# Performance work log

Hardware: AMD Instinct MI355X
Metric: run time of the kernel (lower is better)

## Reference

```python
import jax, jax.numpy as jnp
from jax import lax
import numpy as np

D_MODEL = 2048
BATCH = 4
SEQ = 2048
DEPTH = 2

HEAD_DIM = 128
N_MIX_HEADS = D_MODEL // HEAD_DIM
A_HEADS = N_MIX_HEADS // 4
B_HEADS = (N_MIX_HEADS - A_HEADS) // 2
C_HEADS = N_MIX_HEADS - A_HEADS - B_HEADS
C_KV_HEADS = 2
A_KEY_DIM = 128
A_CHUNK = 16
DILATED_PATTERNS = ((128, 1), (512, 4), (2048, 16))
C_WINDOW = 128
BLOCK = 128
ROPE_THETA = 500000.0
ROPE_DIM = HEAD_DIM // 4
D_FF = 5632
CONV_WIDTH = 3
LN_EPS = 1e-5
ALPHA = (2 * DEPTH) ** 0.25
BETA = (8 * DEPTH) ** -0.25

A_KEY_WIDTH = A_HEADS * A_KEY_DIM
A_WIDTH = A_HEADS * HEAD_DIM
B_WIDTH = B_HEADS * HEAD_DIM
C_WIDTH = C_HEADS * HEAD_DIM
C_KV_WIDTH = C_KV_HEADS * HEAD_DIM
MIX_WIDTH = A_WIDTH + B_WIDTH + C_WIDTH
PROJ_SIZES = (A_KEY_WIDTH, A_KEY_WIDTH, A_WIDTH, A_WIDTH,
              B_WIDTH, B_WIDTH, B_WIDTH,
              C_WIDTH, C_KV_WIDTH, C_KV_WIDTH)
VALUE_BLOCKS = (2, 6, 9)


def layer_norm(x, g, b):
    xf = x.astype(jnp.float32)
    mu = jnp.mean(xf, -1, keepdims=True)
    var = jnp.mean(jnp.square(xf - mu), -1, keepdims=True)
    return ((xf - mu) * lax.rsqrt(var + LN_EPS) * g.astype(jnp.float32) + b.astype(jnp.float32)).astype(x.dtype)


def rms_norm(x, g):
    xf = x.astype(jnp.float32)
    return xf * lax.rsqrt(jnp.mean(jnp.square(xf), -1, keepdims=True) + LN_EPS) * g.astype(jnp.float32)


def rope_tables(seq):
    inv = ROPE_THETA ** (-jnp.arange(0, ROPE_DIM, 2, dtype=jnp.float32) / ROPE_DIM)
    ang = jnp.arange(seq, dtype=jnp.float32)[:, None] * inv[None, :]
    return jnp.cos(ang), jnp.sin(ang)


def partial_rope(x, cos, sin):
    half = ROPE_DIM // 2
    xr = x[..., :ROPE_DIM].astype(jnp.float32)
    x1, x2 = xr[..., :half], xr[..., half:]
    rot = jnp.concatenate([x1 * cos - x2 * sin, x2 * cos + x1 * sin], -1)
    return jnp.concatenate([rot.astype(x.dtype), x[..., ROPE_DIM:]], -1)


def banded_attention(q, k, v, max_lag, sink=None):
    b, h, L, dh = q.shape
    nb = -(-L // BLOCK)
    pad = nb * BLOCK - L
    padw = ((0, 0), (0, 0), (0, pad), (0, 0))
    qb = jnp.pad(q, padw).reshape(b, h, nb, BLOCK, dh)
    kb = jnp.pad(k, padw).reshape(b, h, nb, BLOCK, dh)
    vb = jnp.pad(v, padw).reshape(b, h, nb, BLOCK, dh)
    shift = ((0, 0), (0, 0), (1, 0), (0, 0), (0, 0))
    kk = jnp.concatenate([jnp.pad(kb, shift)[:, :, :-1], kb], axis=3)
    vv = jnp.concatenate([jnp.pad(vb, shift)[:, :, :-1], vb], axis=3)
    s = jnp.einsum('bhnqd,bhnkd->bhnqk', qb, kk, preferred_element_type=jnp.float32) * (dh ** -0.5)
    r = jnp.arange(BLOCK)[:, None]
    c = jnp.arange(2 * BLOCK)[None, :]
    lag = BLOCK + r - c
    kpos = (jnp.arange(nb)[:, None, None] - 1) * BLOCK + c[None]
    valid = ((lag >= 0) & (lag <= max_lag))[None] & (kpos >= 0)
    s = jnp.where(valid, s, -jnp.inf)
    m = jnp.max(s, -1)
    if sink is not None:
        sk = sink.astype(jnp.float32)[None, :, None, None]
        m = jnp.maximum(m, sk)
    e = jnp.exp(s - m[..., None])
    denom = jnp.sum(e, -1)
    if sink is not None:
        denom = denom + jnp.exp(sk - m)
    out = jnp.einsum('bhnqk,bhnkd->bhnqd', e, vv.astype(jnp.float32)) / denom[..., None]
    lse = m + jnp.log(denom)
    out = out.reshape(b, h, nb * BLOCK, dh)[:, :, :L].astype(q.dtype)
    return out, lse.reshape(b, h, nb * BLOCK)[:, :, :L]


def dilated_attention(q, k, v):
    b, h, S, dh = q.shape
    outs, lses = [], []
    for window, dil in DILATED_PATTERNS:
        L = S // dil
        def split(t):
            return t.reshape(b, h, L, dil, dh).transpose(0, 1, 3, 2, 4).reshape(b, h * dil, L, dh)
        o, lse = banded_attention(split(q), split(k), split(v), window // dil)
        outs.append(o.reshape(b, h, dil, L, dh).transpose(0, 1, 3, 2, 4).reshape(b, h, S, dh))
        lses.append(lse.reshape(b, h, dil, L).transpose(0, 1, 3, 2).reshape(b, h, S))
    w = jax.nn.softmax(jnp.stack(lses, 0), axis=0)
    out = jnp.einsum('pbhs,pbhsd->bhsd', w, jnp.stack(outs, 0).astype(jnp.float32))
    return out.astype(q.dtype)


def hgrn2(q, f_logit, i, g, lb, norm_w):
    b, S, _ = q.shape
    n = S // A_CHUNK
    def chunks(t, dim):
        return t.astype(jnp.float32).reshape(b, n, A_CHUNK, A_HEADS, dim).transpose(0, 3, 1, 2, 4)
    qc = jax.nn.silu(chunks(q, A_KEY_DIM))
    fg = lb.astype(jnp.float32).reshape(A_HEADS, 1, 1, A_KEY_DIM) + \
        (1.0 - lb.astype(jnp.float32).reshape(A_HEADS, 1, 1, A_KEY_DIM)) * jax.nn.sigmoid(chunks(f_logit, A_KEY_DIM))
    kc = 1.0 - fg
    vc = chunks(i, HEAD_DIM)
    bcum = jnp.cumsum(jnp.log(fg), axis=3)
    causal = jnp.tril(jnp.ones((A_CHUNK, A_CHUNK), dtype=bool))
    diff = bcum[:, :, :, :, None, :] - bcum[:, :, :, None, :, :]
    decay = jnp.exp(jnp.where(causal[:, :, None], diff, -jnp.inf))
    att = jnp.einsum('bhnik,bhnjk,bhnijk->bhnij', qc, kc, decay)
    o_intra = jnp.einsum('bhnij,bhnjv->bhniv', att, vc)
    blast = bcum[:, :, :, -1:, :]
    upd = jnp.einsum('bhnck,bhncv->bhnkv', kc * jnp.exp(blast - bcum), vc)
    cdec = jnp.exp(blast[:, :, :, 0, :])
    def step(state, inp):
        dec, u = inp
        return dec[..., None] * state + u, state
    s0 = jnp.zeros((b, A_HEADS, A_KEY_DIM, HEAD_DIM), jnp.float32)
    _, s_prev = lax.scan(step, s0, (jnp.moveaxis(cdec, 2, 0), jnp.moveaxis(upd, 2, 0)))
    s_prev = jnp.moveaxis(s_prev, 0, 2)
    o_inter = jnp.einsum('bhnck,bhnkv->bhncv', qc * jnp.exp(bcum), s_prev)
    o = (o_intra + o_inter).transpose(0, 2, 3, 1, 4).reshape(b, S, A_HEADS, HEAD_DIM)
    o = rms_norm(o, norm_w).reshape(b, S, A_WIDTH)
    return (o * jax.nn.silu(g.astype(jnp.float32))).astype(q.dtype)


def mixer_sublayer(x, w_in, lb, a_norm_w, c_sink, w_out, cos, sin):
    b, S, _ = x.shape
    proj = x @ w_in
    idx = [int(t) for t in np.cumsum(PROJ_SIZES)[:-1]]
    qA, fA, iA, gA, qB, kB, vB, qC, kC, vC = jnp.split(proj, idx, axis=-1)
    def heads(t, nh):
        return t.reshape(b, S, nh, HEAD_DIM).transpose(0, 2, 1, 3)
    def merge(t):
        return t.transpose(0, 2, 1, 3).reshape(b, S, -1)
    oA = hgrn2(qA, fA, iA, gA, lb, a_norm_w)
    oB = dilated_attention(partial_rope(heads(qB, B_HEADS), cos, sin),
                           partial_rope(heads(kB, B_HEADS), cos, sin), heads(vB, B_HEADS))
    rep = C_HEADS // C_KV_HEADS
    kCh = jnp.repeat(partial_rope(heads(kC, C_KV_HEADS), cos, sin), rep, axis=1)
    vCh = jnp.repeat(heads(vC, C_KV_HEADS), rep, axis=1)
    oC, _ = banded_attention(partial_rope(heads(qC, C_HEADS), cos, sin), kCh, vCh, C_WINDOW - 1, c_sink)
    mixed = jnp.concatenate([oA, merge(oB), merge(oC)], axis=-1)
    return mixed @ w_out


def conv_ffn(x, w_gate, w_up, conv_w, conv_b, w_down):
    S = x.shape[1]
    g = x @ w_gate
    u = x @ w_up
    gp = jnp.pad(g, ((0, 0), (CONV_WIDTH - 1, 0), (0, 0)))
    gc = conv_b
    for j in range(CONV_WIDTH):
        gc = gc + conv_w[j] * gp[:, j:j + S]
    return (jax.nn.silu(gc) * u) @ w_down


def setup_inputs(seed: int = 0) -> dict:
    key = jax.random.key(seed)
    ks = jax.random.split(key, 24)
    f32 = jnp.float32
    x = jax.random.normal(ks[0], (BATCH, SEQ, D_MODEL), f32)
    blocks = []
    for j, size in enumerate(PROJ_SIZES):
        w = jax.random.normal(ks[1 + j], (DEPTH, D_MODEL, size), f32) * D_MODEL ** -0.5
        if j in VALUE_BLOCKS:
            w = w * BETA
        blocks.append(w)
    w_in = jnp.concatenate(blocks, axis=-1)
    lb_logits = jax.random.normal(ks[11], (DEPTH, A_KEY_WIDTH), f32)
    a_norm_w = 1.0 + 0.02 * jax.random.normal(ks[12], (DEPTH, HEAD_DIM), f32)
    c_sinks = jax.random.normal(ks[13], (DEPTH, C_HEADS), f32)
    w_out = jax.random.normal(ks[14], (DEPTH, MIX_WIDTH, D_MODEL), f32) * (MIX_WIDTH ** -0.5) * BETA
    ln1_g = 1.0 + 0.02 * jax.random.normal(ks[15], (DEPTH, D_MODEL), f32)
    ln1_b = 0.02 * jax.random.normal(ks[16], (DEPTH, D_MODEL), f32)
    w_gate = jax.random.normal(ks[17], (DEPTH, D_MODEL, D_FF), f32) * D_MODEL ** -0.5
    w_up = jax.random.normal(ks[18], (DEPTH, D_MODEL, D_FF), f32) * (D_MODEL ** -0.5) * BETA
    conv_w = jax.random.normal(ks[19], (DEPTH, CONV_WIDTH, D_FF), f32) * CONV_WIDTH ** -0.5
    conv_b = 0.02 * jax.random.normal(ks[20], (DEPTH, D_FF), f32)
    w_down = jax.random.normal(ks[21], (DEPTH, D_FF, D_MODEL), f32) * (D_FF ** -0.5) * BETA
    ln2_g = 1.0 + 0.02 * jax.random.normal(ks[22], (DEPTH, D_MODEL), f32)
    ln2_b = 0.02 * jax.random.normal(ks[23], (DEPTH, D_MODEL), f32)
    return {"x": x, "w_in": w_in, "lb_logits": lb_logits, "a_norm_w": a_norm_w, "c_sinks": c_sinks,
            "w_out": w_out, "ln1_g": ln1_g, "ln1_b": ln1_b, "w_gate": w_gate, "w_up": w_up,
            "conv_w": conv_w, "conv_b": conv_b, "w_down": w_down, "ln2_g": ln2_g, "ln2_b": ln2_b}


def reference(x, w_in, lb_logits, a_norm_w, c_sinks, w_out, ln1_g, ln1_b, w_gate, w_up,
              conv_w, conv_b, w_down, ln2_g, ln2_b):
    cos, sin = rope_tables(x.shape[1])
    lbs = jnp.cumsum(jax.nn.softmax(lb_logits.astype(jnp.float32), axis=0), axis=0)
    lbs = lbs - lbs[0]
    for l in range(DEPTH):
        y = mixer_sublayer(x, w_in[l], lbs[l], a_norm_w[l], c_sinks[l], w_out[l], cos, sin)
        x = layer_norm(ALPHA * x + y, ln1_g[l], ln1_b[l])
        y = conv_ffn(x, w_gate[l], w_up[l], conv_w[l], conv_b[l], w_down[l])
        x = layer_norm(ALPHA * x + y, ln2_g[l], ln2_b[l])
    return x
```

## Files before the change

kernel.hip:

```cpp
#include <hip/hip_runtime.h>
#include <hip/hip_cooperative_groups.h>
#include <cstdio>
#include <cstdint>
namespace cg = cooperative_groups;
namespace pg8 {
#define PG8_LAS __attribute__((address_space(3)))
typedef unsigned short bf16_t;
typedef short bf16x8 __attribute__((ext_vector_type(8)));
typedef float f32x4 __attribute__((ext_vector_type(4)));
typedef unsigned u32x4 __attribute__((ext_vector_type(4)));
constexpr int BM = 256, BK = 64, HALF = 128, HTB = HALF * BK * 2  , STAGE_BYTES = 8 * HTB, NXCD = 8, WGM = 8;

__host__ __device__ __forceinline__ int lds_byte(int r, int c) { const int st = (r >> 4) * 2 + (c >> 5), rr = r & 15, cc = c & 31, ob = rr * 64 + cc * 2; return st * 1024 + (ob ^ (((ob >> 9) & 1) << 5)); }
__host__ __device__ __forceinline__ void stage_rc(int b, int& R, int& C) { const int st = b / 1024, sb = b % 1024, swz = sb ^ (((sb >> 9) & 1) << 5); R = (st >> 1) * 16 + swz / 64; C = (st & 1) * 32 + (swz % 64) / 2; }
__host__ __device__ __forceinline__ int perm32(int rho) { const int n = rho >> 4, i = rho & 15; return 8 * (i >> 2) + 4 * n + (i & 3); }

struct Unit { int pm, pn; };

struct StaticOrder {
    int nM, nN, nwg, G, c;
    __host__ __device__ void init(int M, int N, int G_, int c_) { nM = M / BM; nN = N / BM; nwg = nM * nN; G = G_; c = c_; }
    __host__ __device__ bool next(int i, Unit& u) const {
        const long L = (long)i * G + c; if (L >= nwg) return false;
        int wgid = (int)L; { const int q = nwg / NXCD, r = nwg % NXCD, xcd = wgid % NXCD, off = wgid / NXCD; wgid = (xcd < r ? xcd * (q + 1) : r * (q + 1) + (xcd - r) * q) + off; }
// ... 226 lines not shown
typedef float f32x4 __attribute__((ext_vector_type(4)));
typedef unsigned u32x4 __attribute__((ext_vector_type(4)));
typedef unsigned u32x2 __attribute__((ext_vector_type(2)));
constexpr int M_TOK = 8192, SEQ = 2048, DM = 2048, INW = 5632, FF = 5632, GUW = 11264;
constexpr float ALPHA = 1.4142135623730951f, LN_EPS = 1e-5f;
constexpr size_t MiB = 1u << 20;
constexpr size_t WS_ROPE = 64 * 1024, WS_LBS = 320 * 1024;
constexpr size_t WS_WIN = 1 * MiB, WS_WOUT = 23 * MiB, WS_WGU = 31 * MiB, WS_WDN = 75 * MiB;
constexpr size_t WS_XB = 97 * MiB, WS_XRES = 129 * MiB, WS_R = 193 * MiB;
constexpr size_t WS_PROJ = WS_R, WS_MIXED = WS_R + 88 * MiB, WS_OBP = WS_R + 120 * MiB, WS_OA = WS_R + 156 * MiB, WS_LSE = WS_R + 172 * MiB;
constexpr size_t WS_GU = WS_R;
constexpr size_t WS_QT = WS_R + 173 * MiB, WS_KH = WS_R + 181 * MiB, WS_KT = WS_R + 189 * MiB, WS_EB = WS_R + 197 * MiB;
constexpr size_t WS_END = 448 * MiB;
constexpr int LDS_BYTES = 141312 + 1024;
constexpr int NWAVES = 8, NTHR = 512;

__device__ __forceinline__ float bf2f(unsigned short v) { return __uint_as_float((unsigned)v << 16); }
__device__ __forceinline__ unsigned f2bf(float f) { unsigned u = __float_as_uint(f); return (u + 0x7fffu + ((u >> 16) & 1u)) >> 16; }
__device__ __forceinline__ unsigned pk2(float lo, float hi) { return pg8::cvt_pk_bf16(lo, hi); }
__device__ __forceinline__ float wave_sum(float v) {
#pragma unroll
    for (int o = 1; o < 64; o <<= 1) v += __shfl_xor(v, o);
    return v;
}
#define LDS_WAIT() asm volatile("s_waitcnt lgkmcnt(0)" ::: "memory")

__device__ __forceinline__ void transpose_item(const float* W, int K, int N, bf16_t* WT, int k0, int n0, int new_n0, int lane) {
    typedef float f32x2 __attribute__((ext_vector_type(2)));
    const float* src = W + (size_t)k0 * N + n0 + 2 * lane;
    bf16_t* d0 = WT + (size_t)(new_n0 + 2 * lane) * K + k0; bf16_t* d1 = d0 + K;
#pragma unroll
    for (int hb = 0; hb < 2; ++hb) {
        f32x2 v[32];
#pragma unroll
        for (int i = 0; i < 32; ++i) v[i] = __builtin_nontemporal_load((const f32x2*)(src + (size_t)(32 * hb + i) * N));
#pragma unroll
        for (int q = 0; q < 4; ++q) { u32x4 a, c;
            a.x = pk2(v[8 * q][0], v[8 * q + 1][0]); a.y = pk2(v[8 * q + 2][0], v[8 * q + 3][0]); a.z = pk2(v[8 * q + 4][0], v[8 * q + 5][0]); a.w = pk2(v[8 * q + 6][0], v[8 * q + 7][0]);
            c.x = pk2(v[8 * q][1], v[8 * q + 1][1]); c.y = pk2(v[8 * q + 2][1], v[8 * q + 3][1]); c.z = pk2(v[8 * q + 4][1], v[8 * q + 5][1]); c.w = pk2(v[8 * q + 6][1], v[8 * q + 7][1]);
            *(u32x4*)(d0 + 32 * hb + 8 * q) = a; *(u32x4*)(d1 + 32 * hb + 8 * q) = c; }
    }
}

struct Ptrs {
    const float* in[15]; float* out; unsigned char* ws;
};

__device__ __forceinline__ void convert_weights(const Ptrs& P, int l, int gw, int NGW, int lane) {
    constexpr int I_IN = 32 * 44, I_OUT = 32 * 16, I_G = 32 * 44, I_D = 88 * 16;
    constexpr int NITEMS = I_IN + I_OUT + 2 * I_G + I_D;
    bf16_t* Win_t = (bf16_t*)(P.ws + WS_WIN); bf16_t* Wout_t = (bf16_t*)(P.ws + WS_WOUT); bf16_t* Wgu_t = (bf16_t*)(P.ws + WS_WGU); bf16_t* Wdn_t = (bf16_t*)(P.ws + WS_WDN);
    const float* w_in = P.in[1] + (size_t)l * DM * INW; const float* w_out = P.in[5] + (size_t)l * DM * DM;
    const float* w_gate = P.in[8] + (size_t)l * DM * FF; const float* w_up = P.in[9] + (size_t)l * DM * FF; const float* w_down = P.in[12] + (size_t)l * FF * DM;
    for (int it = gw; it < NITEMS; it += NGW) {
        int r = it;
        if (r < I_IN) { const int kb = r / 44, nb = r % 44, n0 = 128 * nb; const int nn = (nb < 8) ? ((nb & 3) * 256 + (nb >> 2) * 128) : n0;
            transpose_item(w_in, DM, INW, Win_t, 64 * kb, n0, nn, lane); continue; } r -= I_IN;
        if (r < I_OUT) { transpose_item(w_out, DM, DM, Wout_t, 64 * (r / 16), 128 * (r % 16), 128 * (r % 16), lane); continue; } r -= I_OUT;
        if (r < I_G) { transpose_item(w_gate, DM, FF, Wgu_t, 64 * (r / 44), 128 * (r % 44), 128 * (r % 44), lane); continue; } r -= I_G;
        if (r < I_G) { transpose_item(w_up, DM, FF, Wgu_t, 64 * (r / 44), 128 * (r % 44), FF + 128 * (r % 44), lane); continue; } r -= I_G;
        transpose_item(w_down, FF, DM, Wdn_t, 64 * (r / 16), 128 * (r % 16), 128 * (r % 16), lane);
    }
}

__device__ __forceinline__ void ln_row(const float* zrow, const float* gam, const float* bet, float* out_f, bf16_t* out_b, int lane) {
    f32x4 v[8]; float s = 0.f;
#pragma unroll
    for (int j = 0; j < 8; ++j) { v[j] = *(const f32x4*)(zrow + 4 * lane + 256 * j); s += (v[j][0] + v[j][1]) + (v[j][2] + v[j][3]); }
    const float mean = wave_sum(s) * (1.f / 2048.f); float s2 = 0.f;
#pragma unroll
    for (int j = 0; j < 8; ++j) { v[j] = v[j] - mean; s2 += (v[j][0] * v[j][0] + v[j][1] * v[j][1]) + (v[j][2] * v[j][2] + v[j][3] * v[j][3]); }
    const float rstd = 1.f / sqrtf(wave_sum(s2) * (1.f / 2048.f) + LN_EPS);
#pragma unroll
    for (int j = 0; j < 8; ++j) { const f32x4 gg = *(const f32x4*)(gam + 4 * lane + 256 * j), bb = *(const f32x4*)(bet + 4 * lane + 256 * j);
        const f32x4 o = v[j] * rstd * gg + bb;
        if (out_f) *(f32x4*)(out_f + 4 * lane + 256 * j) = o;
        if (out_b) { u32x2 w; w.x = pk2(o[0], o[1]); w.y = pk2(o[2], o[3]); *(u32x2*)(out_b + 4 * lane + 256 * j) = w; } }
}

__device__ __forceinline__ void attn_item(LAS unsigned char* lds, const bf16_t* proj, int b, int qcol, int kcol, int vcol, int dil, int res, int nb, int maxlag,
                                          bool hasSink, float sink, bf16_t* out, int ldo, int ocol, float* lsep, int tid, int wid, int lane) {
    constexpr int KROW = 272, VROW = 528;
    LAS unsigned char* Ks = lds; LAS unsigned char* Vs = lds + 256 * KROW;
    const int tk0 = (nb - 1) * 128;
#pragma unroll
    for (int i = 0; i < 8; ++i) { const int e = tid + 512 * i, key = e >> 4, ch = e & 15, tau = tk0 + key;
        u32x4 v = {0u, 0u, 0u, 0u};
        if (tau >= 0) v = *(const u32x4*)(proj + (size_t)(b * SEQ + tau * dil + res) * INW + kcol + ch * 8);
        *(LAS u32x4*)(Ks + key * KROW + ch * 16) = v; }
#pragma unroll
    for (int i = 0; i < 4; ++i) { const int e = tid + 512 * i, ch = (e & 1) | (((e >> 6) & 7) << 1), kp = ((e >> 1) & 31) | ((e >> 9) << 5), tau0 = tk0 + 2 * kp;
        u32x4 a = {0u, 0u, 0u, 0u}, c = {0u, 0u, 0u, 0u};
        if (tau0 >= 0) { a = *(const u32x4*)(proj + (size_t)(b * SEQ + tau0 * dil + res) * INW + vcol + ch * 8); c = *(const u32x4*)(proj + (size_t)(b * SEQ + (tau0 + 1) * dil + res) * INW + vcol + ch * 8); }
#pragma unroll
        for (int q = 0; q < 4; ++q) {
            *(LAS unsigned*)(Vs + (ch * 8 + 2 * q) * VROW + kp * 4) = (a[q] & 0xffffu) | (c[q] << 16);
            *(LAS unsigned*)(Vs + (ch * 8 + 2 * q + 1) * VROW + kp * 4) = (a[q] >> 16) | (c[q] & 0xffff0000u); } }
    __syncthreads();
    const int l15 = lane & 15, g = lane >> 4;
    const int r = 16 * wid + l15, tq = (nb * 128 + r) * dil + res; const size_t qrow = (size_t)b * SEQ + tq;
    bf16x8 Qf[4];
#pragma unroll
    for (int kk = 0; kk < 4; ++kk) Qf[kk] = *(const bf16x8*)(proj + qrow * INW + qcol + 32 * kk + 8 * g);
    f32x4 S[10];
#pragma unroll
    for (int i = 0; i < 10; ++i) { const int kt = wid + i, ktc = kt < 15 ? kt : 15; f32x4 acc = {0.f, 0.f, 0.f, 0.f};
#pragma unroll
        for (int kk = 0; kk < 4; ++kk) { const bf16x8 A = *(const LAS bf16x8*)(Ks + (16 * ktc + l15) * KROW + (32 * kk + 8 * g) * 2); acc = __builtin_amdgcn_mfma_f32_16x16x32_bf16(A, Qf[kk], acc, 0, 0, 0); }
        S[i] = acc; }
    const float scale = 0.08838834764831845f;
    float mx = -1e30f;
#pragma unroll
    for (int i = 0; i < 10; ++i)
#pragma unroll
        for (int j = 0; j < 4; ++j) { const int c = 16 * (wid + i) + 4 * g + j, lag = 128 + r - c; const bool valid = (wid + i < 16) && lag >= 0 && lag <= maxlag && (tk0 + c >= 0);
            const float s = valid ? S[i][j] * scale : -1e30f; S[i][j] = s; mx = fmaxf(mx, s); }
    mx = fmaxf(mx, __shfl_xor(mx, 16)); mx = fmaxf(mx, __shfl_xor(mx, 32));
    if (hasSink) mx = fmaxf(mx, sink);
    float sum = 0.f;
#pragma unroll
    for (int i = 0; i < 10; ++i)
#pragma unroll
        for (int j = 0; j < 4; ++j) { const float p = __expf(S[i][j] - mx); S[i][j] = p; sum += p; }
    sum += __shfl_xor(sum, 16); sum += __shfl_xor(sum, 32);
    if (hasSink) sum += __expf(sink - mx);
    bf16x8 Pf[5];
#pragma unroll
    for (int sl = 0; sl < 5; ++sl) { u32x4 w; w.x = pk2(S[2 * sl][0], S[2 * sl][1]); w.y = pk2(S[2 * sl][2], S[2 * sl][3]); w.z = pk2(S[2 * sl + 1][0], S[2 * sl + 1][1]); w.w = pk2(S[2 * sl + 1][2], S[2 * sl + 1][3]); Pf[sl] = __builtin_bit_cast(bf16x8, w); }
    const float inv = 1.f / sum;
#pragma unroll
    for (int dt = 0; dt < 8; ++dt) { f32x4 acc = {0.f, 0.f, 0.f, 0.f}; const int d = 16 * dt + l15;
#pragma unroll
        for (int sl = 0; sl < 5; ++sl) { const int k0 = (wid + 2 * sl) < 15 ? (wid + 2 * sl) : 15, k1 = (wid + 2 * sl + 1) < 15 ? (wid + 2 * sl + 1) : 15;
            const u32x2 lo = *(const LAS u32x2*)(Vs + d * VROW + (16 * k0 + 4 * g) * 2), hi = *(const LAS u32x2*)(Vs + d * VROW + (16 * k1 + 4 * g) * 2);
            u32x4 w; w.x = lo.x; w.y = lo.y; w.z = hi.x; w.w = hi.y;
            acc = __builtin_amdgcn_mfma_f32_16x16x32_bf16(__builtin_bit_cast(bf16x8, w), Pf[sl], acc, 0, 0, 0); }
        acc = acc * inv; u32x2 w; w.x = pk2(acc[0], acc[1]); w.y = pk2(acc[2], acc[3]);
        *(u32x2*)(out + qrow * ldo + ocol + 16 * dt + 4 * g) = w; }
    if (lsep && g == 0) lsep[qrow * 6] = mx + __logf(sum);
    __syncthreads();
}

constexpr int HG_QT = 0, HG_KH = 17408, HG_V = 34816, HG_KT = 52224, HG_EB = 68608, HG_BUF = 70656;
struct HgRegs { u32x4 q[2], k[2], v[2], t[2], e; };
__device__ __forceinline__ void hgrn_load(HgRegs& R, const bf16_t* QTg, const bf16_t* KHg, const bf16_t* KTg, const float* EBg, const bf16_t* proj, int b, int h, int r, int tid) {
    const size_t row0 = (size_t)b * SEQ + 64 * r; const size_t c0 = row0 >> 4;
#pragma unroll
    for (int i = 0; i < 2; ++i) { const int e = tid + 512 * i, row = e >> 4, ch = e & 15;
        R.q[i] = *(const u32x4*)(QTg + (row0 + row) * 512 + h * 128 + ch * 8);
        R.k[i] = *(const u32x4*)(KHg + (row0 + row) * 512 + h * 128 + ch * 8);
        R.v[i] = *(const u32x4*)(proj + (row0 + row) * INW + 1024 + h * 128 + ch * 8);
        const int chk = e >> 8, wi = e & 255;
        R.t[i] = *(const u32x4*)(KTg + ((c0 + chk) * 512 + h * 128) * 16 + wi * 8); }
    R.e = (u32x4){0u, 0u, 0u, 0u};
    if (tid < 128) { const int chk = tid >> 5, wi = tid & 31; R.e = *(const u32x4*)(EBg + (c0 + chk) * 512 + h * 128 + wi * 4); }
}
__device__ __forceinline__ void hgrn_store(const HgRegs& R, LAS unsigned char* base, int tid) {
#pragma unroll
    for (int i = 0; i < 2; ++i) { const int e = tid + 512 * i, row = e >> 4, ch = e & 15;
        *(LAS u32x4*)(base + HG_QT + row * 272 + ch * 16) = R.q[i];
        *(LAS u32x4*)(base + HG_KH + row * 272 + ch * 16) = R.k[i];
        *(LAS u32x4*)(base + HG_V + row * 272 + ch * 16) = R.v[i];
        *(LAS u32x4*)(base + HG_KT + e * 16) = R.t[i]; }
    if (tid < 128) *(LAS u32x4*)(base + HG_EB + tid * 16) = R.e;
}
__device__ __forceinline__ void hgrn_compute(LAS unsigned char* base, f32x4 (&S)[8], float* oA, int b, int h, int r, int wid, int lane) {
    const int l15 = lane & 15, g = lane >> 4;
    bf16x4 Vf[4]; f32x4 o[4];
#pragma unroll
    for (int ch = 0; ch < 4; ++ch) {
        bf16x8 Kf[4], Qf[4];
#pragma unroll
        for (int p = 0; p < 4; ++p) { const int off = ((16 * ch + l15) * 136 + 32 * p + 4 * g) * 2;
            const u32x2 a = *(const LAS u32x2*)(base + HG_QT + off), a2 = *(const LAS u32x2*)(base + HG_QT + off + 32);
            const u32x2 c = *(const LAS u32x2*)(base + HG_KH + off), c2 = *(const LAS u32x2*)(base + HG_KH + off + 32);
            u32x4 w; w.x = a.x; w.y = a.y; w.z = a2.x; w.w = a2.y; Qf[p] = __builtin_bit_cast(bf16x8, w);
            w.x = c.x; w.y = c.y; w.z = c2.x; w.w = c2.y; Kf[p] = __builtin_bit_cast(bf16x8, w); }
        const LAS bf16_t* vp = (const LAS bf16_t*)(base + HG_V + (16 * ch + 4 * g) * 272 + (16 * wid + l15) * 2);
        u32x2 vw; vw.x = (unsigned)vp[0] | ((unsigned)vp[136] << 16); vw.y = (unsigned)vp[272] | ((unsigned)vp[408] << 16);
        Vf[ch] = __builtin_bit_cast(bf16x4, vw);
        f32x4 att = {0.f, 0.f, 0.f, 0.f};
#pragma unroll
        for (int p = 0; p < 4; ++p) att = __builtin_amdgcn_mfma_f32_16x16x32_bf16(Kf[p], Qf[p], att, 0, 0, 0);
#pragma unroll
        for (int j = 0; j < 4; ++j) att[j] = (4 * g + j <= l15) ? att[j] : 0.f;
        u32x2 aw; aw.x = pk2(att[0], att[1]); aw.y = pk2(att[2], att[3]);
        o[ch] = __builtin_amdgcn_mfma_f32_16x16x16bf16_1k(__builtin_bit_cast(bf16x4, aw), Vf[ch], (f32x4){0.f, 0.f, 0.f, 0.f}, 0, 0, 0);
        asm volatile("" ::: "memory");
    }
#pragma unroll
    for (int ch = 0; ch < 4; ++ch) {
        f32x4 eb[8]; bf16x4 Kt[8]; bf16x8 Qf[4];
#pragma unroll
        for (int p = 0; p < 4; ++p) { const int off = ((16 * ch + l15) * 136 + 32 * p + 4 * g) * 2;
            const u32x2 a = *(const LAS u32x2*)(base + HG_QT + off), a2 = *(const LAS u32x2*)(base + HG_QT + off + 32);
            u32x4 w; w.x = a.x; w.y = a.y; w.z = a2.x; w.w = a2.y; Qf[p] = __builtin_bit_cast(bf16x8, w); }
#pragma unroll
        for (int kt = 0; kt < 8; ++kt) { eb[kt] = *(const LAS f32x4*)(base + HG_EB + (ch * 128 + 16 * kt + 4 * g) * 4);
            Kt[kt] = __builtin_bit_cast(bf16x4, *(const LAS u32x2*)(base + HG_KT + (ch * 128 + 16 * kt + l15) * 32 + 8 * g)); }
        f32x4 o2 = {0.f, 0.f, 0.f, 0.f};
#pragma unroll
        for (int p = 0; p < 4; ++p) { u32x4 w; w.x = pk2(S[2 * p][0], S[2 * p][1]); w.y = pk2(S[2 * p][2], S[2 * p][3]); w.z = pk2(S[2 * p + 1][0], S[2 * p + 1][1]); w.w = pk2(S[2 * p + 1][2], S[2 * p + 1][3]);
            if (p & 1) o2 = __builtin_amdgcn_mfma_f32_16x16x32_bf16(Qf[p], __builtin_bit_cast(bf16x8, w), o2, 0, 0, 0);
            else o[ch] = __builtin_amdgcn_mfma_f32_16x16x32_bf16(Qf[p], __builtin_bit_cast(bf16x8, w), o[ch], 0, 0, 0); }
#pragma unroll
        for (int kt = 0; kt < 8; ++kt) S[kt] = __builtin_amdgcn_mfma_f32_16x16x16bf16_1k(Kt[kt], Vf[ch], S[kt] * eb[kt], 0, 0, 0);
        const f32x4 ov = o[ch] + o2;
        float* op = oA + (size_t)(b * SEQ + 64 * r + 16 * ch + 4 * g) * 512 + h * 128 + 16 * wid + l15;
#pragma unroll
        for (int j = 0; j < 4; ++j) op[(size_t)j * 512] = ov[j];
        asm volatile("" ::: "memory");
    }
}
__device__ __forceinline__ void hgrn_block(LAS unsigned char* lds, const bf16_t* QTg, const bf16_t* KHg, const bf16_t* KTg, const float* EBg, const bf16_t* proj, float* oA, int b, int h, int tid, int wid, int lane) {
    f32x4 S[8];
#pragma unroll
    for (int i = 0; i < 8; ++i) S[i] = (f32x4){0.f, 0.f, 0.f, 0.f};
    HgRegs R;
    hgrn_load(R, QTg, KHg, KTg, EBg, proj, b, h, 0, tid);
    hgrn_store(R, lds, tid);
    __syncthreads();
#pragma unroll 1
    for (int r = 0; r < 32; ++r) {
        if (r + 1 < 32) hgrn_load(R, QTg, KHg, KTg, EBg, proj, b, h, r + 1, tid);
        hgrn_compute(lds + (r & 1) * HG_BUF, S, oA, b, h, r, wid, lane);
        if (r + 1 < 32) hgrn_store(R, lds + ((r + 1) & 1) * HG_BUF, tid);
        __syncthreads();
    }
}
typedef __attribute__((address_space(1))) unsigned gu32;
#define XB_TMO      128
#define XB_XCNT(j)  (256  + 64 * (j))
#define XB_XSUB(j)  (1280 + 64 * (j))
#define XB_XGEN(j)  (2304 + 64 * (j))
#define XB_TOP      3328
#define XB_TOPGEN   3392
#define XCD_BAR_WORDS 3456
#define XB_SPIN_CAP (1u << 18)

__device__ __forceinline__ unsigned xb_ld(unsigned* p)              { return __hip_atomic_load(p, __ATOMIC_RELAXED, __HIP_MEMORY_SCOPE_AGENT); }
__device__ __forceinline__ unsigned xb_add(unsigned* p, unsigned v) { return __hip_atomic_fetch_add(p, v, __ATOMIC_RELAXED, __HIP_MEMORY_SCOPE_AGENT); }
__device__ __forceinline__ unsigned xb_xcc_id() { return (unsigned)__builtin_amdgcn_s_getreg((3 << 11) | 20) & 0xFu; }
#define XB_SPIN(cond, bar) do { unsigned _sp = 0; while (cond) { __builtin_amdgcn_s_sleep(1); \
    if ((++_sp & 255u) == 0u) { if (xb_ld(&(bar)[XB_TMO])) break; if (_sp > XB_SPIN_CAP) { atomicAdd(&(bar)[XB_TMO], 1u); break; } } } } while (0)

struct XcdBarrier {
    unsigned* bar; unsigned x;
    volatile LAS unsigned* st;
};

__device__ __forceinline__ XcdBarrier xcd_barrier_post(unsigned* bar, volatile LAS unsigned* st) {
    XcdBarrier b; b.bar = bar; b.x = xb_xcc_id(); b.st = st;
    if (threadIdx.x == 0) (void)xb_add(&bar[XB_XCNT(b.x)], 1u);
    return b;
}
__device__ __forceinline__ void xcd_barrier_complete(unsigned* bar, unsigned x, unsigned& nloc, unsigned& nx) {
    const unsigned G = gridDim.x * gridDim.y * gridDim.z;
    unsigned sum, cnt, mine, sp = 0u;
    for (;;) {
        sum = 0u; cnt = 0u; mine = 0u;
#pragma unroll
        for (unsigned j = 0; j < 16; ++j) { const unsigned c = xb_ld(&bar[XB_XCNT(j)]); sum += c; cnt += (c > 0u) ? 1u : 0u; mine = (j == x) ? c : mine; }
        if (sum == G) break;
        __builtin_amdgcn_s_sleep(1);
        if ((++sp & 255u) == 0u) { if (xb_ld(&bar[XB_TMO])) break; if (sp > XB_SPIN_CAP) { atomicAdd(&bar[XB_TMO], 1u); break; } }
    }
    nloc = mine > 0u ? mine : 1u; nx = cnt > 0u ? cnt : 1u;
}

__device__ __forceinline__ void xcd_barrier(const XcdBarrier& b) {
    asm volatile("s_waitcnt vmcnt(0)" ::: "memory");
    __syncthreads();
    if (threadIdx.x == 0) {
        unsigned* bar = b.bar;
        __builtin_amdgcn_s_waitcnt(0);
        unsigned nloc = b.st[0], nx = b.st[1];
        if (nloc == 0u) { xcd_barrier_complete(bar, b.x, nloc, nx); b.st[0] = nloc; b.st[1] = nx; }
        const unsigned old = xb_add(&bar[XB_XSUB(b.x)], 1u);
        const unsigned gen = old / nloc;
        if (old + 1u == (gen + 1u) * nloc) {
            __builtin_amdgcn_fence(__ATOMIC_RELEASE, "agent");
            asm volatile("s_waitcnt vmcnt(0)" ::: "memory");
            const unsigned og = xb_add(&bar[XB_TOP], 1u);
            const unsigned tg = og / nx;
            if (og + 1u == (tg + 1u) * nx) xb_add(&bar[XB_TOPGEN], 1u);
            else XB_SPIN(xb_ld(&bar[XB_TOPGEN]) == tg, bar);
            __builtin_amdgcn_fence(__ATOMIC_ACQUIRE, "agent");
            xb_add(&bar[XB_XGEN(b.x)], 1u);
            asm volatile("s_waitcnt vmcnt(0)" ::: "memory");
        } else {
            XB_SPIN(xb_ld(&bar[XB_XGEN(b.x)]) == gen, bar);
            __builtin_amdgcn_fence(__ATOMIC_ACQUIRE, "agent");
            asm volatile("s_waitcnt vmcnt(0)" ::: "memory");
        }
    }
    __syncthreads();
}

#ifndef PHASE_MASK
#define PHASE_MASK 0xffff
#endif
#ifndef PROBE_ATT
#define PROBE_ATT 1
#endif
#ifndef PROBE_HG
#define PROBE_HG 1
#endif
#ifndef PROBE_P2A
#define PROBE_P2A 1
#endif
#ifndef PROBE_SYNC
#define PROBE_SYNC 1
#endif
#ifndef PROBE_CVT
#define PROBE_CVT 1
#endif
#define GSYNC() do { for (int s_ = 0; s_ < PROBE_SYNC; ++s_) xcd_barrier(xbar); } while (0)
__global__ void __launch_bounds__(NTHR, 2) fwd_megakernel(Ptrs P) {
    extern __shared__ __attribute__((aligned(16))) unsigned char lds_raw[];
    cg::grid_group grid = cg::this_grid();
    LAS unsigned char* lds = (LAS unsigned char*)lds_raw;
    int tid_ = threadIdx.x; asm volatile("" : "+v"(tid_));
    int tid = tid_, lane = tid & 63, wid = __builtin_amdgcn_readfirstlane(tid >> 6);
#define RETID() do { tid_ = threadIdx.x; asm volatile("" : "+v"(tid_)); tid = tid_; lane = tid & 63; wid = __builtin_amdgcn_readfirstlane(tid >> 6); } while (0)
    const int G = gridDim.x, bx = blockIdx.x;
    if (tid_ < 32) ((LAS unsigned*)(lds + 141312))[tid_] = 0u;
    __syncthreads();
    const XcdBarrier xbar = xcd_barrier_post((unsigned*)P.ws, (volatile LAS unsigned*)(lds + 141312 + 32));
    const int NGW = G * NWAVES;
#define gw (bx * NWAVES + wid)
#define WSB() ({ size_t z_ = 0; asm volatile("" : "+s"(z_)); P.ws + z_; })
#define rope ((float*)(WSB() + WS_ROPE))
#define lbs ((float*)(WSB() + WS_LBS))
#define Win_t ((bf16_t*)(WSB() + WS_WIN))
#define Wout_t ((bf16_t*)(WSB() + WS_WOUT))
#define Wgu_t ((bf16_t*)(WSB() + WS_WGU))
#define Wdn_t ((bf16_t*)(WSB() + WS_WDN))
#define xb ((bf16_t*)(WSB() + WS_XB))
#define xres ((float*)(WSB() + WS_XRES))
#define proj ((bf16_t*)(WSB() + WS_PROJ))
#define mixed ((bf16_t*)(WSB() + WS_MIXED))
#define oBp ((bf16_t*)(WSB() + WS_OBP))
#define oA ((float*)(WSB() + WS_OA))
#define lseB ((float*)(WSB() + WS_LSE))
#define gu ((bf16_t*)(WSB() + WS_GU))
#define QTg ((bf16_t*)(WSB() + WS_QT))
#define KHg ((bf16_t*)(WSB() + WS_KH))
#define KTg ((bf16_t*)(WSB() + WS_KT))
#define EBg ((float*)(WSB() + WS_EB))
#define Z (P.out)

    for (int c_ = 0; c_ < PROBE_CVT; ++c_) convert_weights(P, 0, gw, NGW, lane);
    {
        const float* x = P.in[0]; bf16_t* const xb_ = xb; float* const rope_ = rope; float* const lbs_ = lbs;
        for (size_t i = (size_t)bx * NTHR + tid; i < (size_t)M_TOK * DM / 8; i += (size_t)G * NTHR) {
            const f32x4 a = *(const f32x4*)(x + i * 8), c = *(const f32x4*)(x + i * 8 + 4);
            u32x4 w; w.x = pk2(a[0], a[1]); w.y = pk2(a[2], a[3]); w.z = pk2(c[0], c[1]); w.w = pk2(c[2], c[3]);
            *(u32x4*)(xb_ + i * 8) = w; }
        const double CF[16] = {0.15915494309189535, 0.0700865215877985, 0.03086376340470123, 0.013591370636193905, 0.005985185712713705, 0.002635675898667414, 0.001160663641240061, 0.0005111175045375439,
                               0.00022507907903927653, 9.911730936901935e-05, 4.364795279280289e-05, 1.9221100684944863e-05, 8.464330808241401e-06, 3.727408601915352e-06, 1.6414262627950345e-06, 7.228293068832865e-07};
        for (int i = bx * NTHR + tid; i < SEQ * 16; i += G * NTHR) { const int pos = i >> 4, fi = i & 15;
            double cf = CF[0];
#pragma unroll
            for (int q = 1; q < 16; ++q) cf = (fi == q) ? CF[q] : cf;
            double rev = (double)pos * cf; rev -= __builtin_floor(rev); const float rv = (float)rev;
            rope_[pos * 32 + fi] = __builtin_amdgcn_cosf(rv); rope_[pos * 32 + 16 + fi] = __builtin_amdgcn_sinf(rv); }
        if (bx == 0) { const float* lg = P.in[2]; const float l0 = lg[tid], l1 = lg[512 + tid]; lbs_[tid] = 0.f; lbs_[512 + tid] = 1.f / (1.f + __expf(l0 - l1)); }
    }
    grid.sync();

#pragma unroll 1
    for (int l = 0; l < 2; ++l) {
        if (PHASE_MASK & (1 << 1))
        {
            pg8::Gemm g{xb, Win_t, M_TOK, INW, DM, DM}; pg8::StaticOrder S; S.init(M_TOK, INW, G, bx);
            pg8::EpiProj E{proj, INW, rope, QTg, KHg, KTg, EBg, lbs + l * 512};
            pg8::gemm_phase<pg8::EpiProj, pg8::StaticOrder, true, true>(lds, g, S, E);
        }
        GSYNC();
        RETID();
        if (PHASE_MASK & (1 << 2))
        {
            for (int rep_ = 0; rep_ < PROBE_P2A; ++rep_) {
            const int NH = (G > 32) ? 16 : 0;
            unsigned char* const wsl = WSB(); bf16_t* const proj_ = (bf16_t*)(wsl + WS_PROJ); bf16_t* const mixed_ = (bf16_t*)(wsl + WS_MIXED); bf16_t* const oBp_ = (bf16_t*)(wsl + WS_OBP); float* const lseB_ = (float*)(wsl + WS_LSE);
            if (bx < NH || NH == 0) {
                for (int it = bx; it < 16 * PROBE_HG; it += (NH ? NH : G)) hgrn_block(lds, (bf16_t*)(wsl + WS_QT), (bf16_t*)(wsl + WS_KH), (bf16_t*)(wsl + WS_KT), (float*)(wsl + WS_EB), proj_, (float*)(wsl + WS_OA), (it & 15) >> 2, it & 3, tid, wid, lane);
            }
            if (bx >= NH) {
                const float* sinks = P.in[4] + l * 6;
                for (int it = bx - NH; it < 1536; it += G - NH) {
                    const int type = it / 384, j = it % 384;
                    int b = j / 96, h = (j % 96) / 16, rr = j % 16;
                    int qcol, kcol, vcol, dil = 1, res = 0, nb = rr, maxlag = 128, ldo = 768, ocol = h * 128; bool hs = false; float sk = 0.f; bf16_t* outp; float* lsep = nullptr;
                    if (type == 0) { qcol = 4352 + h * 128; kcol = 5120 + (h / 3) * 128; vcol = kcol + 256; maxlag = 127; hs = true; sk = sinks[h]; outp = mixed_; ldo = DM; ocol = 1280 + h * 128; }
                    else { const int p = type - 1; qcol = 2048 + h * 128; kcol = qcol + 768; vcol = qcol + 1536;
                        if (p == 1) { dil = 4; res = rr >> 2; nb = rr & 3; } else if (p == 2) { dil = 16; res = rr; nb = 0; }
                        outp = oBp_ + (size_t)p * M_TOK * 768; lsep = lseB_ + (size_t)p * M_TOK * 6 + h; }
                    for (int ra_ = 0; ra_ < PROBE_ATT; ++ra_) attn_item(lds, proj_, b, qcol, kcol, vcol, dil, res, nb, maxlag, hs, sk, outp, ldo, ocol, lsep, tid, wid, lane);
                }
            }
            }
        }
        GSYNC();
        RETID();
        if (PHASE_MASK & (1 << 3))
        {
            const float* nw = P.in[3] + l * 128;
            unsigned char* const wsl = WSB(); const bf16_t* const proj_ = (const bf16_t*)(wsl + WS_PROJ); bf16_t* const mixed_ = (bf16_t*)(wsl + WS_MIXED); const bf16_t* const oBp_ = (const bf16_t*)(wsl + WS_OBP); const float* const lseB_ = (const float*)(wsl + WS_LSE); const float* const oA_ = (const float*)(wsl + WS_OA);
            for (int row = gw; row < M_TOK; row += NGW) {
                { const float* op = oA_ + (size_t)row * 512 + 8 * lane; const f32x4 a = *(const f32x4*)op, c = *(const f32x4*)(op + 4);
                  float ss = (a[0] * a[0] + a[1] * a[1]) + (a[2] * a[2] + a[3] * a[3]) + (c[0] * c[0] + c[1] * c[1]) + (c[2] * c[2] + c[3] * c[3]);
                  ss += __shfl_xor(ss, 1); ss += __shfl_xor(ss, 2); ss += __shfl_xor(ss, 4); ss += __shfl_xor(ss, 8);
                  const float rstd = 1.f / sqrtf(ss * (1.f / 128.f) + LN_EPS);
                  const u32x4 gv = *(const u32x4*)(proj_ + (size_t)row * INW + 1536 + 8 * lane);
                  const f32x4 n0 = *(const f32x4*)(nw + (8 * lane & 127)), n1 = *(const f32x4*)(nw + (8 * lane & 127) + 4);
                  float o[8];
#pragma unroll
                  for (int i = 0; i < 8; ++i) { const float gg = __uint_as_float((i & 1) ? (gv[i >> 1] & 0xffff0000u) : (gv[i >> 1] << 16)); const float ov = (i < 4 ? a[i] : c[i - 4]), nn = (i < 4 ? n0[i] : n1[i - 4]);
                      o[i] = ov * rstd * nn * (gg / (1.f + __expf(-gg))); }
                  u32x4 w; w.x = pk2(o[0], o[1]); w.y = pk2(o[2], o[3]); w.z = pk2(o[4], o[5]); w.w = pk2(o[6], o[7]);
                  *(u32x4*)(mixed_ + (size_t)row * DM + 8 * lane) = w; }
#pragma unroll
                for (int rep = 0; rep < 2; ++rep) { const int chn = lane + 64 * rep;
                    if (chn < 96) { const int h = chn >> 4;
                        const float l0 = lseB_[(size_t)row * 6 + h], l1 = lseB_[((size_t)M_TOK + row) * 6 + h], l2 = lseB_[((size_t)2 * M_TOK + row) * 6 + h];
                        const float mm = fmaxf(l0, fmaxf(l1, l2)); float w0 = __expf(l0 - mm), w1 = __expf(l1 - mm), w2 = __expf(l2 - mm); const float iw = 1.f / (w0 + w1 + w2); w0 *= iw; w1 *= iw; w2 *= iw;
                        const u32x4 a = *(const u32x4*)(oBp_ + (size_t)row * 768 + 8 * chn), c = *(const u32x4*)(oBp_ + ((size_t)M_TOK + row) * 768 + 8 * chn), d = *(const u32x4*)(oBp_ + ((size_t)2 * M_TOK + row) * 768 + 8 * chn);
                        u32x4 w;
#pragma unroll
                        for (int q = 0; q < 4; ++q) { const float lo = w0 * __uint_as_float(a[q] << 16) + w1 * __uint_as_float(c[q] << 16) + w2 * __uint_as_float(d[q] << 16);
                            const float hi = w0 * __uint_as_float(a[q] & 0xffff0000u) + w1 * __uint_as_float(c[q] & 0xffff0000u) + w2 * __uint_as_float(d[q] & 0xffff0000u); w[q] = pk2(lo, hi); }
                        *(u32x4*)(mixed_ + (size_t)row * DM + 512 + 8 * chn) = w; } }
            }
        }
        GSYNC();
        if (PHASE_MASK & (1 << 4))
        {
            pg8::Gemm g{mixed, Wout_t, M_TOK, DM, DM, DM}; pg8::StaticOrder S; S.init(M_TOK, DM, G, bx);
            pg8::EpiZ E{(l == 0) ? P.in[0] : (const float*)xres, Z, ALPHA};
            pg8::gemm_phase<pg8::EpiZ, pg8::StaticOrder, true, true>(lds, g, S, E);
        }
        GSYNC();
        RETID();
        { float* const xres_ = xres; bf16_t* const xb_ = xb; for (int row = gw; row < M_TOK; row += NGW) ln_row(Z + (size_t)row * DM, P.in[6] + l * DM, P.in[7] + l * DM, xres_ + (size_t)row * DM, xb_ + (size_t)row * DM, lane); }
        GSYNC();
        if (PHASE_MASK & (1 << 5))
        {
            pg8::Gemm g{xb, Wgu_t, M_TOK, GUW, DM, DM}; pg8::StaticOrder S; S.init(M_TOK, GUW, G, bx);
            pg8::EpiStore E{gu, GUW};
            pg8::gemm_phase<pg8::EpiStore, pg8::StaticOrder, true, true>(lds, g, S, E);
        }
        GSYNC();
        RETID();
        if (PHASE_MASK & (1 << 6))
        {
            const float* cw = P.in[10] + (size_t)l * 3 * FF; const float* cb = P.in[11] + (size_t)l * FF; bf16_t* const gu_ = gu;
            for (int it = gw; it < 256 * 11; it += NGW) { const int rb = it / 11, cgp = it % 11, c0 = 512 * cgp + 8 * lane, m0 = 32 * rb;
                float w0[8], w1[8], w2[8], bb[8], g2[8], g1[8];
#pragma unroll
                for (int i = 0; i < 8; ++i) { w0[i] = cw[c0 + i]; w1[i] = cw[FF + c0 + i]; w2[i] = cw[2 * FF + c0 + i]; bb[i] = cb[c0 + i]; g2[i] = 0.f; g1[i] = 0.f; }
                if ((m0 & (SEQ - 1)) != 0) { const u32x4 a = *(const u32x4*)(gu_ + (size_t)(m0 - 2) * GUW + c0), c = *(const u32x4*)(gu_ + (size_t)(m0 - 1) * GUW + c0);
#pragma unroll
                    for (int q = 0; q < 4; ++q) { g2[2 * q] = __uint_as_float(a[q] << 16); g2[2 * q + 1] = __uint_as_float(a[q] & 0xffff0000u); g1[2 * q] = __uint_as_float(c[q] << 16); g1[2 * q + 1] = __uint_as_float(c[q] & 0xffff0000u); } }
#pragma unroll 4
                for (int i = 0; i < 32; ++i) { bf16_t* rp = gu_ + (size_t)(m0 + i) * GUW + c0; const u32x4 a = *(const u32x4*)rp, uu = *(const u32x4*)(rp + FF);
                    float g0[8], hh[8];
#pragma unroll
                    for (int q = 0; q < 4; ++q) { g0[2 * q] = __uint_as_float(a[q] << 16); g0[2 * q + 1] = __uint_as_float(a[q] & 0xffff0000u); }
#pragma unroll
                    for (int q = 0; q < 8; ++q) { const float gc = bb[q] + w0[q] * g2[q] + w1[q] * g1[q] + w2[q] * g0[q]; const float uv = __uint_as_float((q & 1) ? (uu[q >> 1] & 0xffff0000u) : (uu[q >> 1] << 16));
                        hh[q] = gc / (1.f + __expf(-gc)) * uv; g2[q] = g1[q]; g1[q] = g0[q]; }
                    u32x4 w; w.x = pk2(hh[0], hh[1]); w.y = pk2(hh[2], hh[3]); w.z = pk2(hh[4], hh[5]); w.w = pk2(hh[6], hh[7]);
                    *(u32x4*)(rp + FF) = w; }
            }
        }
        GSYNC();
        if (PHASE_MASK & (1 << 7))
        {
            pg8::Gemm g{gu + FF, Wdn_t, M_TOK, DM, FF, GUW}; pg8::StaticOrder S; S.init(M_TOK, DM, G, bx);
            pg8::EpiZ E{xres, Z, ALPHA};
            pg8::gemm_phase<pg8::EpiZ, pg8::StaticOrder, true, true>(lds, g, S, E);
        }
        GSYNC();
        RETID();
        if (l == 0) {
            { float* const xres_ = xres; bf16_t* const xb_ = xb; for (int row = gw; row < M_TOK; row += NGW) ln_row(Z + (size_t)row * DM, P.in[13], P.in[14], xres_ + (size_t)row * DM, xb_ + (size_t)row * DM, lane); }
            convert_weights(P, 1, gw, NGW, lane);
            GSYNC();
        } else {
            for (int row = gw; row < M_TOK; row += NGW) ln_row(Z + (size_t)row * DM, P.in[13] + DM, P.in[14] + DM, Z + (size_t)row * DM, nullptr, lane);
        }
    }
}

extern "C" void kernel_launch(void* const* d_in, const int* in_sizes, int n_in, void* d_out, int out_size, void* d_ws, size_t ws_size, hipStream_t stream) {
    static int grid_blocks = 0;
    if (grid_blocks == 0) {
        if (n_in != 15 || ws_size < WS_END) { fprintf(stderr, "kernel_launch: unexpected n_in %d / ws_size %zu\n", n_in, ws_size); grid_blocks = -1; return; }
        int dev = 0, cus = 0, per_cu = 0;
        hipGetDevice(&dev); hipDeviceGetAttribute(&cus, hipDeviceAttributeMultiprocessorCount, dev);
        hipFuncSetAttribute((const void*)fwd_megakernel, hipFuncAttributeMaxDynamicSharedMemorySize, LDS_BYTES);
        hipOccupancyMaxActiveBlocksPerMultiprocessor(&per_cu, (const void*)fwd_megakernel, NTHR, LDS_BYTES);
        if (per_cu < 1) { fprintf(stderr, "kernel_launch: occupancy query says %d blocks/CU\n", per_cu); per_cu = 1; }
        grid_blocks = cus;
        (void)hipGetLastError();
    }
    if (grid_blocks < 0) return;
    if (hipMemsetAsync(d_ws, 0, 16384, stream) != hipSuccess) { fprintf(stderr, "memset failed\n"); return; }
    Ptrs p{};
    for (int i = 0; i < 15; ++i) p.in[i] = (const float*)d_in[i];
    p.out = (float*)d_out; p.ws = (unsigned char*)d_ws;
    void* args[] = {&p};
    hipError_t e = hipLaunchCooperativeKernel((const void*)fwd_megakernel, dim3(grid_blocks), dim3(NTHR), args, LDS_BYTES, stream);
    if (e != hipSuccess) fprintf(stderr, "cooperative launch failed: %s (grid %d)\n", hipGetErrorString(e), grid_blocks);
}
```

Before: 2.434 ms.

## Split HGRN blocks across value columns and use dynamic work queue for attention items

Each HGRN head block is now split into four value-column slices (64 work items instead of 16), with only two waves computing per slice while all waves load and stage data. This spreads the sequential recurrence over more workgroups instead of reserving 16 dedicated blocks. Attention items are then pulled from a global atomic counter so workgroups that finish HGRN early take more attention work. The risk is redundant Q/K loads per slice, idle waves during compute, and counter contention. The counter must also be zeroed per layer.

```diff
diff --git a/kernel.hip b/kernel.hip
--- a/kernel.hip
+++ b/kernel.hip
@@ -402,8 +402,7 @@
         R.v[i] = *(const u32x4*)(proj + (row0 + row) * INW + 1024 + h * 128 + ch * 8);
         const int chk = e >> 8, wi = e & 255;
         R.t[i] = *(const u32x4*)(KTg + ((c0 + chk) * 512 + h * 128) * 16 + wi * 8); }
-    R.e = (u32x4){0u, 0u, 0u, 0u};
-    if (tid < 128) { const int chk = tid >> 5, wi = tid & 31; R.e = *(const u32x4*)(EBg + (c0 + chk) * 512 + h * 128 + wi * 4); }
+    { const int t7 = tid & 127, chk = t7 >> 5, wi = t7 & 31; R.e = *(const u32x4*)(EBg + (c0 + chk) * 512 + h * 128 + wi * 4); }
 }
 __device__ __forceinline__ void hgrn_store(const HgRegs& R, LAS unsigned char* base, int tid) {
 #pragma unroll
@@ -412,9 +411,16 @@
         *(LAS u32x4*)(base + HG_KH + row * 272 + ch * 16) = R.k[i];
         *(LAS u32x4*)(base + HG_V + row * 272 + ch * 16) = R.v[i];
         *(LAS u32x4*)(base + HG_KT + e * 16) = R.t[i]; }
-    if (tid < 128) *(LAS u32x4*)(base + HG_EB + tid * 16) = R.e;
-}
-__device__ __forceinline__ void hgrn_compute(LAS unsigned char* base, f32x4 (&S)[8], float* oA, int b, int h, int r, int wid, int lane) {
+    *(LAS u32x4*)(base + HG_EB + (tid & 127) * 16) = R.e;
+}
+__device__ __forceinline__ void hgrn_flush(const f32x4 (&ov)[4], float* oA, int b, int h, int r, int voff, int lane) {
+    const int l15 = lane & 15, g = lane >> 4;
+#pragma unroll
+    for (int ch = 0; ch < 4; ++ch) { float* op = oA + (size_t)(b * SEQ + 64 * r + 16 * ch + 4 * g) * 512 + h * 128 + voff + l15;
+#pragma unroll
+        for (int j = 0; j < 4; ++j) op[(size_t)j * 512] = ov[ch][j]; }
+}
+__device__ __forceinline__ void hgrn_compute(LAS unsigned char* base, f32x4 (&S)[8], f32x4 (&ov)[4], int voff, int lane) {
     const int l15 = lane & 15, g = lane >> 4;
     bf16x4 Vf[4]; f32x4 o[4];
 #pragma unroll
@@ -426,7 +432,7 @@
             const u32x2 c = *(const LAS u32x2*)(base + HG_KH + off), c2 = *(const LAS u32x2*)(base + HG_KH + off + 32);
             u32x4 w; w.x = a.x; w.y = a.y; w.z = a2.x; w.w = a2.y; Qf[p] = __builtin_bit_cast(bf16x8, w);
             w.x = c.x; w.y = c.y; w.z = c2.x; w.w = c2.y; Kf[p] = __builtin_bit_cast(bf16x8, w); }
-        const LAS bf16_t* vp = (const LAS bf16_t*)(base + HG_V + (16 * ch + 4 * g) * 272 + (16 * wid + l15) * 2);
+        const LAS bf16_t* vp = (const LAS bf16_t*)(base + HG_V + (16 * ch + 4 * g) * 272 + (voff + l15) * 2);
         u32x2 vw; vw.x = (unsigned)vp[0] | ((unsigned)vp[136] << 16); vw.y = (unsigned)vp[272] | ((unsigned)vp[408] << 16);
         Vf[ch] = __builtin_bit_cast(bf16x4, vw);
         f32x4 att = {0.f, 0.f, 0.f, 0.f};
@@ -455,26 +461,28 @@
             else o[ch] = __builtin_amdgcn_mfma_f32_16x16x32_bf16(Qf[p], __builtin_bit_cast(bf16x8, w), o[ch], 0, 0, 0); }
 #pragma unroll
         for (int kt = 0; kt < 8; ++kt) S[kt] = __builtin_amdgcn_mfma_f32_16x16x16bf16_1k(Kt[kt], Vf[ch], S[kt] * eb[kt], 0, 0, 0);
-        const f32x4 ov = o[ch] + o2;
-        float* op = oA + (size_t)(b * SEQ + 64 * r + 16 * ch + 4 * g) * 512 + h * 128 + 16 * wid + l15;
-#pragma unroll
-        for (int j = 0; j < 4; ++j) op[(size_t)j * 512] = ov[j];
+        ov[ch] = o[ch] + o2;
         asm volatile("" ::: "memory");
     }
 }
-__device__ __forceinline__ void hgrn_block(LAS unsigned char* lds, const bf16_t* QTg, const bf16_t* KHg, const bf16_t* KTg, const float* EBg, const bf16_t* proj, float* oA, int b, int h, int tid, int wid, int lane) {
+__device__ __forceinline__ void hgrn_block(LAS unsigned char* lds, const bf16_t* QTg, const bf16_t* KHg, const bf16_t* KTg, const float* EBg, const bf16_t* proj, float* oA, int b, int h, int vq, int tid, int wid, int lane) {
     f32x4 S[8];
 #pragma unroll
     for (int i = 0; i < 8; ++i) S[i] = (f32x4){0.f, 0.f, 0.f, 0.f};
+    const int voff = 32 * vq + 16 * wid;
     HgRegs R;
     hgrn_load(R, QTg, KHg, KTg, EBg, proj, b, h, 0, tid);
     hgrn_store(R, lds, tid);
     __syncthreads();
 #pragma unroll 1
     for (int r = 0; r < 32; ++r) {
-        if (r + 1 < 32) hgrn_load(R, QTg, KHg, KTg, EBg, proj, b, h, r + 1, tid);
-        hgrn_compute(lds + (r & 1) * HG_BUF, S, oA, b, h, r, wid, lane);
-        if (r + 1 < 32) hgrn_store(R, lds + ((r + 1) & 1) * HG_BUF, tid);
+        const int rn = (r + 1 < 32) ? r + 1 : 31;
+        hgrn_load(R, QTg, KHg, KTg, EBg, proj, b, h, rn, tid);
+        f32x4 ov[4];
+        if (wid < 2) hgrn_compute(lds + (r & 1) * HG_BUF, S, ov, voff, lane);
+        asm volatile("s_waitcnt vmcnt(0)" ::: "memory");
+        hgrn_store(R, lds + ((r + 1) & 1) * HG_BUF, tid);
+        if (wid < 2) hgrn_flush(ov, oA, b, h, r, voff, lane);
         __syncthreads();
     }
 }
@@ -632,14 +640,19 @@
         if (PHASE_MASK & (1 << 2))
         {
             for (int rep_ = 0; rep_ < PROBE_P2A; ++rep_) {
-            const int NH = (G > 32) ? 16 : 0;
             unsigned char* const wsl = WSB(); bf16_t* const proj_ = (bf16_t*)(wsl + WS_PROJ); bf16_t* const mixed_ = (bf16_t*)(wsl + WS_MIXED); bf16_t* const oBp_ = (bf16_t*)(wsl + WS_OBP); float* const lseB_ = (float*)(wsl + WS_LSE);
-            if (bx < NH || NH == 0) {
-                for (int it = bx; it < 16 * PROBE_HG; it += (NH ? NH : G)) hgrn_block(lds, (bf16_t*)(wsl + WS_QT), (bf16_t*)(wsl + WS_KH), (bf16_t*)(wsl + WS_KT), (float*)(wsl + WS_EB), proj_, (float*)(wsl + WS_OA), (it & 15) >> 2, it & 3, tid, wid, lane);
-            }
-            if (bx >= NH) {
+            for (int it = bx; it < 64 * PROBE_HG; it += G)
+                hgrn_block(lds, (bf16_t*)(wsl + WS_QT), (bf16_t*)(wsl + WS_KH), (bf16_t*)(wsl + WS_KT), (float*)(wsl + WS_EB), proj_, (float*)(wsl + WS_OA), (it & 63) >> 4, (it >> 2) & 3, it & 3, tid, wid, lane);
+            {
                 const float* sinks = P.in[4] + l * 6;
-                for (int it = bx - NH; it < 1536; it += G - NH) {
+                unsigned* const ctr = (unsigned*)P.ws + 3600 + l;
+                volatile LAS unsigned* const slot = (volatile LAS unsigned*)(lds + 141312 + 64);
+                for (;;) {
+                    if (tid == 0) slot[0] = __hip_atomic_fetch_add(ctr, 1u, __ATOMIC_RELAXED, __HIP_MEMORY_SCOPE_AGENT);
+                    __syncthreads();
+                    const int it = (int)slot[0];
+                    __syncthreads();
+                    if (it >= 1536) break;
                     const int type = it / 384, j = it % 384;
                     int b = j / 96, h = (j % 96) / 16, rr = j % 16;
                     int qcol, kcol, vcol, dil = 1, res = 0, nb = rr, maxlag = 128, ldo = 768, ocol = h * 128; bool hs = false; float sk = 0.f; bf16_t* outp; float* lsep = nullptr;
```

Result: faster. 2.261 ms (-7.1%).
